# Kernel tuning notes

Hardware: AMD Instinct MI355X
Metric: run time of the kernel (lower is better)

The kernel has to match this reference:

```python
import jax, jax.numpy as jnp
from jax import lax
import numpy as np


D_MODEL = 1024
BATCH = 16
SEQ = 2048
DEPTH = 4

GRID_W = 64
CTX_LEN = 256
N_MIXERS = 4
EPS = 1e-6
ROPE_THETA = 10000.0
NEG_INF = -1e30
Q_BLOCK = 128
HEAD_DIM = 64
D_FF = -(-(8 * D_MODEL) // (3 * 256)) * 256
SWA_HEADS = D_MODEL // HEAD_DIM
SWA_KV_HEADS = 4
SWA_WINDOW = 128
NA_HEADS = D_MODEL // HEAD_DIM
NA_KH = 8
NA_KW = 16
NA_QCB = 16
NA_SLAB = 2 * NA_KW
POOL_WINDOWS = (2, 4, 8, 16)
POOL_GROUPS = len(POOL_WINDOWS)
POOL_DG = D_MODEL // POOL_GROUPS
MLA_HEADS = 16
MLA_NOPE = 64
MLA_ROPE = 32
MLA_V = 64
MLA_Q_RANK = 256
MLA_KV_RANK = 128


def n_layers_of(m):
    return len(range(m, DEPTH, N_MIXERS))


def rms_norm(x, g):
    xf = x.astype(jnp.float32)
    y = xf * lax.rsqrt(jnp.mean(xf * xf, axis=-1, keepdims=True) + EPS)
    return (y * g.astype(jnp.float32)).astype(x.dtype)


def modulate(x, g, shift, scale):
    return rms_norm(x, g) * (1 + scale) + shift


def rope_1d(x, pos):
    half = x.shape[-1] // 2
    freqs = ROPE_THETA ** (-jnp.arange(half, dtype=jnp.float32) / half)
    ang = pos.astype(jnp.float32)[:, None] * freqs[None, :]
    cos = jnp.cos(ang)[:, None, :]
    sin = jnp.sin(ang)[:, None, :]
    xf = x.astype(jnp.float32)
    x1, x2 = xf[..., :half], xf[..., half:]
    return jnp.concatenate([x1 * cos - x2 * sin, x1 * sin + x2 * cos], -1).astype(x.dtype)


def rope_2d_axial(x, length):
    t = jnp.arange(length)
    d = x.shape[-1] // 2
    return jnp.concatenate([rope_1d(x[..., :d], t // GRID_W), rope_1d(x[..., d:], t % GRID_W)], -1)


def softmax_f32(s, sink=None):
    if sink is None:
        return jax.nn.softmax(s, axis=-1)
    sink = jnp.broadcast_to(sink, s.shape[:-1] + (1,))
    return jax.nn.softmax(jnp.concatenate([s, sink], -1), axis=-1)[..., :-1]


def swiglu(h, w_gu, w_down):
    gu = h @ w_gu
    return (jax.nn.silu(gu[..., :D_FF]) * gu[..., D_FF:]) @ w_down


def swa_mixer(a_lat, a_ctx, w_qkv, g_q, g_k, sink, w_o, need_ctx):
    B, L, _ = a_lat.shape
    Lc = a_ctx.shape[1]
    Hq, Hk, dh = SWA_HEADS, SWA_KV_HEADS, HEAD_DIM
    G = Hq // Hk
    nq, nk = Hq * dh, Hk * dh
    scale = dh ** -0.5
    qkv = a_lat @ w_qkv
    q = rope_2d_axial(rms_norm(qkv[..., :nq].reshape(B, L, Hq, dh), g_q), L)
    k = rope_2d_axial(rms_norm(qkv[..., nq:nq + nk].reshape(B, L, Hk, dh), g_k), L)
    v = qkv[..., nq + nk:].reshape(B, L, Hk, dh)
    kv_c = a_ctx @ w_qkv[:, nq:]
    k_c = rms_norm(kv_c[..., :nk].reshape(B, Lc, Hk, dh), g_k)
    v_c = kv_c[..., nk:].reshape(B, Lc, Hk, dh)
    sink_g = sink.astype(jnp.float32).reshape(Hk, G)[None, :, :, None, None]
    nb = L // Q_BLOCK
    span = Q_BLOCK + 2 * SWA_WINDOW
    pad = ((0, 0), (SWA_WINDOW, SWA_WINDOW), (0, 0), (0, 0))
    k_p = jnp.pad(k, pad)
    v_p = jnp.pad(v, pad)
    q_blocks = jnp.moveaxis(q.reshape(B, nb, Q_BLOCK, Hk, G, dh), 1, 0)
    ctx_valid = jnp.ones((Q_BLOCK, Lc), bool)

    def block(args):
        b, q_b = args
        start = b * Q_BLOCK
        k_b = jnp.concatenate([lax.dynamic_slice_in_dim(k_p, start, span, 1), k_c], 1)
        v_b = jnp.concatenate([lax.dynamic_slice_in_dim(v_p, start, span, 1), v_c], 1)
        q_pos = start + jnp.arange(Q_BLOCK)
        k_pos = start - SWA_WINDOW + jnp.arange(span)
        valid = (jnp.abs(q_pos[:, None] - k_pos[None, :]) <= SWA_WINDOW) & (k_pos >= 0) & (k_pos < L)
        valid = jnp.concatenate([valid, ctx_valid], 1)
        s = jnp.einsum('bqhgd,bkhd->bhgqk', q_b, k_b, preferred_element_type=jnp.float32) * scale
        p = softmax_f32(jnp.where(valid, s, NEG_INF), sink_g).astype(v_b.dtype)
        return jnp.einsum('bhgqk,bkhd->bqhgd', p, v_b)

    o = lax.map(block, (jnp.arange(nb), q_blocks))
    y_lat = jnp.moveaxis(o, 0, 1).reshape(B, L, nq) @ w_o
    y_ctx = None
    if need_ctx:
        q_c = rms_norm((a_ctx @ w_qkv[:, :nq]).reshape(B, Lc, Hk, G, dh), g_q)
        s = jnp.einsum('bqhgd,bkhd->bhgqk', q_c, k_c, preferred_element_type=jnp.float32) * scale
        p = softmax_f32(s, sink_g).astype(v_c.dtype)
        y_ctx = jnp.einsum('bhgqk,bkhd->bqhgd', p, v_c).reshape(B, Lc, nq) @ w_o
    return y_lat, y_ctx


def na_mixer(a_lat, a_ctx, w_qkv, g_q, g_k, rpb, w_o, need_ctx):
    B, L, _ = a_lat.shape
    Lc = a_ctx.shape[1]
    H, dh = NA_HEADS, HEAD_DIM
    n = H * dh
    scale = dh ** -0.5
    rows = L // GRID_W
    kh = min(NA_KH, rows)
    qkv = a_lat @ w_qkv
    q = rms_norm(qkv[..., :n].reshape(B, rows, GRID_W, H, dh), g_q)
    k = rms_norm(qkv[..., n:2 * n].reshape(B, rows, GRID_W, H, dh), g_k)
    v = qkv[..., 2 * n:].reshape(B, rows, GRID_W, H, dh)
    kv_c = a_ctx @ w_qkv[:, n:]
    k_c = rms_norm(kv_c[..., :n].reshape(B, Lc, H, dh), g_k)
    v_c = kv_c[..., n:].reshape(B, Lc, H, dh)
    ncb = GRID_W // NA_QCB
    q_col = np.arange(GRID_W).reshape(ncb, NA_QCB)
    slab0 = [int(s) for s in np.clip(np.arange(ncb) * NA_QCB - NA_KW // 2, 0, GRID_W - NA_SLAB)]
    col_start = np.clip(q_col - NA_KW // 2, 0, GRID_W - NA_KW)
    key_col = np.asarray(slab0)[:, None] + np.arange(NA_SLAB)
    kc3 = key_col[:, None, :]
    col_valid = (kc3 >= col_start[..., None]) & (kc3 < col_start[..., None] + NA_KW)
    dc_idx = (np.clip(kc3 - q_col[..., None], -(NA_KW - 1), NA_KW - 1) + NA_KW - 1)[:, :, None, :]
    nkey = kh * NA_SLAB
    valid_lat = np.broadcast_to(col_valid[:, :, None, :], (ncb, NA_QCB, kh, NA_SLAB)).reshape(ncb, NA_QCB, nkey)
    valid = jnp.asarray(np.concatenate([valid_lat, np.ones((ncb, NA_QCB, Lc), bool)], -1))
    rpb_f = rpb.astype(jnp.float32)

    def slabs(t):
        return jnp.stack([t[:, :, s:s + NA_SLAB] for s in slab0], 1).reshape(B, ncb, nkey, H, dh)

    def row_step(args):
        r, q_r = args
        r0 = jnp.clip(r - kh // 2, 0, rows - kh)
        k_s = slabs(lax.dynamic_slice_in_dim(k, r0, kh, 1))
        v_s = slabs(lax.dynamic_slice_in_dim(v, r0, kh, 1))
        dr_idx = (r0 + jnp.arange(kh) - r + NA_KH - 1)[None, None, :, None]
        bias = rpb_f[:, dr_idx, dc_idx].reshape(H, ncb, NA_QCB, nkey)
        q_b = q_r.reshape(B, ncb, NA_QCB, H, dh)
        s_lat = jnp.einsum('bjqhd,bjkhd->bhjqk', q_b, k_s, preferred_element_type=jnp.float32) * scale + bias
        s_ctx = jnp.einsum('bjqhd,bkhd->bhjqk', q_b, k_c, preferred_element_type=jnp.float32) * scale
        p = softmax_f32(jnp.where(valid, jnp.concatenate([s_lat, s_ctx], -1), NEG_INF)).astype(v.dtype)
        o = (jnp.einsum('bhjqk,bjkhd->bjqhd', p[..., :nkey], v_s)
             + jnp.einsum('bhjqk,bkhd->bjqhd', p[..., nkey:], v_c))
        return o.reshape(B, GRID_W, H, dh)

    o = lax.map(row_step, (jnp.arange(rows), jnp.moveaxis(q, 1, 0)))
    y_lat = jnp.moveaxis(o, 0, 1).reshape(B, L, n) @ w_o
    y_ctx = None
    if need_ctx:
        q_c = rms_norm((a_ctx @ w_qkv[:, :n]).reshape(B, Lc, H, dh), g_q)
        s = jnp.einsum('bqhd,bkhd->bhqk', q_c, k_c, preferred_element_type=jnp.float32) * scale
        p = softmax_f32(s).astype(v_c.dtype)
        y_ctx = jnp.einsum('bhqk,bkhd->bqhd', p, v_c).reshape(B, Lc, n) @ w_o
    return y_lat, y_ctx


def multi_pool(h):
    B, L, _ = h.shape
    hf = h.astype(jnp.float32)
    cs = jnp.pad(lax.cumsum(hf, axis=1), ((0, 0), (1, 0), (0, 0)))
    t = jnp.arange(L)
    outs = []
    for g, w in enumerate(POOL_WINDOWS):
        lo = jnp.clip(t - w // 2, 0, L)
        hi = jnp.clip(t - w // 2 + w, 0, L)
        cg = cs[..., g * POOL_DG:(g + 1) * POOL_DG]
        outs.append((cg[:, hi] - cg[:, lo]) / (hi - lo).astype(jnp.float32)[None, :, None])
    return (jnp.concatenate(outs, -1) - hf).astype(h.dtype)


def pool_mixer(a_lat, a_ctx, w, b, scale, need_ctx):
    def mix(h):
        B, L, _ = h.shape
        p = multi_pool(h).reshape(B, L, POOL_GROUPS, POOL_DG)
        y = jnp.einsum('blgc,gcd->blgd', p, w) + b
        return y.reshape(B, L, D_MODEL) * scale
    return mix(a_lat), (mix(a_ctx) if need_ctx else None)


def mla_mixer(a_lat, a_ctx, w_a, g_cq, g_ckv, w_uq, w_ukv, g_q, g_k, w_o, need_ctx):
    H, dn, dr, dv = MLA_HEADS, MLA_NOPE, MLA_ROPE, MLA_V
    dqk = dn + dr
    qr = MLA_Q_RANK
    scale = dqk ** -0.5

    def queries(cq_raw):
        B_, L_, _ = cq_raw.shape
        c_q = rms_norm(cq_raw, g_cq)
        return rms_norm((c_q @ w_uq).reshape(B_, L_, H, dqk), g_q)

    def keys_values(kv_raw):
        B_, L_, _ = kv_raw.shape
        c_kv = rms_norm(kv_raw[..., :MLA_KV_RANK], g_ckv)
        k_r = jnp.broadcast_to(kv_raw[..., MLA_KV_RANK:][:, :, None, :], (B_, L_, H, dr))
        kv = (c_kv @ w_ukv).reshape(B_, L_, H, dn + dv)
        k = rms_norm(jnp.concatenate([kv[..., :dn], k_r], -1), g_k)
        return k, kv[..., dn:]

    def rope_part(t):
        return jnp.concatenate([t[..., :dn], rope_2d_axial(t[..., dn:], t.shape[1])], -1)

    B, L, _ = a_lat.shape
    Lc = a_ctx.shape[1]
    proj = a_lat @ w_a
    q = rope_part(queries(proj[..., :qr]))
    k, v = keys_values(proj[..., qr:])
    k = rope_part(k)
    if need_ctx:
        proj_c = a_ctx @ w_a
        q_c = queries(proj_c[..., :qr])
        kv_raw_c = proj_c[..., qr:]
    else:
        kv_raw_c = a_ctx @ w_a[:, qr:]
    k_c, v_c = keys_values(kv_raw_c)
    k_all = jnp.concatenate([k, k_c], 1)
    v_all = jnp.concatenate([v, v_c], 1)
    nb = L // Q_BLOCK
    q_blocks = jnp.moveaxis(q.reshape(B, nb, Q_BLOCK, H, dqk), 1, 0)

    def block(q_b):
        s = jnp.einsum('bqhd,bkhd->bhqk', q_b, k_all, preferred_element_type=jnp.float32) * scale
        p = softmax_f32(s).astype(v_all.dtype)
        return jnp.einsum('bhqk,bkhd->bqhd', p, v_all)

    o = lax.map(block, q_blocks)
    y_lat = jnp.moveaxis(o, 0, 1).reshape(B, L, H * dv) @ w_o
    y_ctx = None
    if need_ctx:
        s = jnp.einsum('bqhd,bkhd->bhqk', q_c, k_c, preferred_element_type=jnp.float32) * scale
        p = softmax_f32(s).astype(v_c.dtype)
        y_ctx = jnp.einsum('bhqk,bkhd->bqhd', p, v_c).reshape(B, Lc, H * dv) @ w_o
    return y_lat, y_ctx


def setup_inputs(seed: int = 0) -> dict:
    key = jax.random.key(seed)
    ks = iter(jax.random.split(key, 48))
# ... rest of the reference not shown
```

## Files before the change

### kernel.hip

```cpp
#include <hip/hip_runtime.h>
#include <hip/hip_cooperative_groups.h>
#include <cstdio>
#include <cstdint>
#include <cmath>
namespace cg = cooperative_groups;

namespace pg8 {
#define PG8_LAS __attribute__((address_space(3)))
typedef unsigned short bf16_t;
typedef short bf16x8 __attribute__((ext_vector_type(8)));
typedef float f32x4 __attribute__((ext_vector_type(4)));
typedef unsigned u32x4 __attribute__((ext_vector_type(4)));
constexpr int BM = 256, BK = 64, HALF = 128, HTB = HALF * BK * 2  , STAGE_BYTES = 8 * HTB, NXCD = 8, WGM = 8;

__host__ __device__ __forceinline__ int lds_byte(int r, int c) { const int st = (r >> 4) * 2 + (c >> 5), rr = r & 15, cc = c & 31, ob = rr * 64 + cc * 2; return st * 1024 + (ob ^ (((ob >> 9) & 1) << 5)); }
__host__ __device__ __forceinline__ void stage_rc(int b, int& R, int& C) { const int st = b / 1024, sb = b % 1024, swz = sb ^ (((sb >> 9) & 1) << 5); R = (st >> 1) * 16 + swz / 64; C = (st & 1) * 32 + (swz % 64) / 2; }
__host__ __device__ __forceinline__ int perm32(int rho) { const int n = rho >> 4, i = rho & 15; return 8 * (i >> 2) + 4 * n + (i & 3); }

struct Unit { int pm, pn; };
struct Gemm { const bf16_t* A; const bf16_t* Bt; int M, N, K, lda, ldb, akoff; };

struct StaticOrder {
    int nM, nN, nwg, G, c;
    __host__ __device__ void init(int M, int N, int G_, int c_) { nM = M / BM; nN = N / BM; nwg = nM * nN; G = G_; c = c_; }
// ... 127 lines not shown
        PG8_WAIT_V(4); PG8_BAR;
        PG8_STAGE(PG8_SB(1, 0), cB + kstep, voffB); PG8_STAGE(PG8_SA(1, 0), cA + kstep, voffA); PG8_STAGE(PG8_SB(1, 1), cB + hstepB + kstep, voffB);
        PG8_WAIT_V(6); PG8_BAR;
    }
    for (;;) {
        const bool has_next = S.next(ui + 1, nxt);
        const char* nA = has_next ? (const char*)g.A + (size_t)nxt.pm * tstepA + (size_t)nxt.pn * akoff : cA; const char* nB = has_next ? (const char*)g.Bt + (size_t)nxt.pn * tstepB : cB;
        for (int t = 0; t < nt; t += 2) {
            const bool last = (t == nt - 2);
            const char* a1 = cA + (size_t)(t + 1) * kstep;
            const char* a2 = last ? nA : cA + (size_t)(t + 2) * kstep; const char* b2 = last ? nB : cB + (size_t)(t + 2) * kstep;
            const char* a3 = a2 + kstep; const char* b3 = b2 + kstep;
            if (last && has_next) S.a_ready(nxt);
            if constexpr (SP2) {
            PG8_LDB(B0, 0, 0); PG8_LDB(B1, 0, 1); PG8_SCHED; PG8_LDA(At, 0, 0); PG8_STAGE(PG8_SA(1, 1), a1 + hstepA, voffA);
            PG8_WAIT_V(8); PG8_WAIT_L(0); PG8_BAR; PG8_MMA(0, 0, At, B0); PG8_MMA(0, 1, At, B1); PG8_BAR; PG8_SCHED;
            PG8_LDA(At, 0, 1); PG8_STAGE(PG8_SB(0, 0), b2, voffB); PG8_STAGE(PG8_SB(0, 1), b2 + hstepB, voffB); PG8_STAGE(PG8_SA(0, 0), a2, voffA);
            PG8_WAIT_V(8); PG8_WAIT_L(0); PG8_BAR; PG8_MMA(1, 0, At, B0); PG8_MMA(1, 1, At, B1); PG8_BAR; PG8_SCHED;
            PG8_LDB(B0, 1, 0); PG8_LDB(B1, 1, 1); PG8_SCHED; PG8_LDA(At, 1, 0); PG8_STAGE(PG8_SA(0, 1), a2 + hstepA, voffA);
            PG8_WAIT_V(8); PG8_WAIT_L(0); PG8_BAR; PG8_MMA(0, 0, At, B0); PG8_MMA(0, 1, At, B1); PG8_BAR; PG8_SCHED;
            PG8_LDA(At, 1, 1); PG8_STAGE(PG8_SB(1, 0), b3, voffB); PG8_STAGE(PG8_SB(1, 1), b3 + hstepB, voffB); PG8_STAGE(PG8_SA(1, 0), a3, voffA);
            PG8_WAIT_V(8); PG8_WAIT_L(0); PG8_BAR; PG8_MMA(1, 0, At, B0); PG8_MMA(1, 1, At, B1); PG8_BAR; PG8_SCHED;
            } else {
            PG8_LDB(B0, 0, 0); PG8_SCHED; PG8_LDA(At, 0, 0); PG8_STAGE(PG8_SA(1, 1), a1 + hstepA, voffA);
            PG8_WAIT_L(8); PG8_BAR; PG8_WAIT_L(0); PG8_MMA(0, 0, At, B0); PG8_BAR; PG8_SCHED;
            PG8_LDB(B1, 0, 1); PG8_STAGE(PG8_SB(0, 0), b2, voffB);
            PG8_BAR; PG8_WAIT_L(0); PG8_MMA(0, 1, At, B1); PG8_BAR;
            PG8_LDA(At, 0, 1); PG8_STAGE(PG8_SA(0, 0), a2, voffA);
            PG8_BAR; PG8_WAIT_L(0); PG8_MMA(1, 0, At, B0); PG8_BAR; PG8_SCHED;
            PG8_STAGE(PG8_SB(0, 1), b2 + hstepB, voffB);
            PG8_WAIT_V(6); PG8_BAR; PG8_MMA(1, 1, At, B1); PG8_BAR;
            PG8_LDB(B0, 1, 0); PG8_SCHED; PG8_LDA(At, 1, 0); PG8_STAGE(PG8_SA(0, 1), a2 + hstepA, voffA);
            PG8_WAIT_L(8); PG8_BAR; PG8_WAIT_L(0); PG8_MMA(0, 0, At, B0); PG8_BAR; PG8_SCHED;
            PG8_LDB(B1, 1, 1); PG8_STAGE(PG8_SB(1, 0), b3, voffB);
            PG8_BAR; PG8_WAIT_L(0); PG8_MMA(0, 1, At, B1); PG8_BAR;
            PG8_LDA(At, 1, 1); PG8_STAGE(PG8_SA(1, 0), a3, voffA);
            PG8_BAR; PG8_WAIT_L(0); PG8_MMA(1, 0, At, B0); PG8_BAR; PG8_SCHED;
            PG8_STAGE(PG8_SB(1, 1), b3 + hstepB, voffB);
            PG8_WAIT_V(6); PG8_BAR; PG8_MMA(1, 1, At, B1); PG8_BAR;
            }
        }
        if constexpr (ALIGN_EPI) { if (wr == 0) PG8_BAR; }
        if constexpr (!Epi::AFTER_DRAIN) { E(acc, cur, wr, wc, fr, fq); S.done(cur); }
        if (!has_next) break;
#pragma unroll
        for (int a = 0; a < 2; ++a)
#pragma unroll
            for (int b = 0; b < 2; ++b)
#pragma unroll
                for (int m = 0; m < 4; ++m)
#pragma unroll
                    for (int n = 0; n < 2; ++n) acc[a][b][m][n] = (f32x4){0.f, 0.f, 0.f, 0.f};
        cur = nxt; cA = nA; cB = nB; ++ui;
        if constexpr (ALIGN_EPI) { if (wr == 1) PG8_BAR; }
    }
    PG8_WAIT_V(0);
    if constexpr (!ALIGN_EPI) { if (wr == 0) PG8_BAR; }
    PG8_BAR;
    if constexpr (Epi::AFTER_DRAIN) { E.fused(acc, cur, wr, wc, fr, fq, lds, wid, lane); S.done(cur); }
#undef PG8_SA
#undef PG8_SB
#undef PG8_STAGE
#undef PG8_LDA
#undef PG8_LDB
#undef PG8_MMA
#undef PG8_WAIT_V
#undef PG8_WAIT_L
#undef PG8_BAR
#undef PG8_SCHED
}
}

using pg8::bf16_t; using pg8::bf16x8; using pg8::f32x4; using pg8::u32x4;
typedef float f32x16 __attribute__((ext_vector_type(16)));
typedef unsigned u32x2 __attribute__((ext_vector_type(2)));
#define LAS __attribute__((address_space(3)))
constexpr int DM = 1024, NBATCH = 16, SEQ = 2048, LAT = NBATCH * SEQ, CTXL = 256, NCTX = NBATCH * CTXL, MTOT = LAT + NCTX, DFF = 2816, MODLD = 6 * DM, NMODB = 17;
constexpr float EPS = 1e-6f, LOG2E = 1.4426950408889634f;
constexpr int NTHREADS = 512, NWAVES = 8;
constexpr int LDS_BYTES = 139264;

constexpr size_t MiB = 1u << 20;
constexpr size_t WS_MOD = 0;
constexpr size_t WS_W = 2 * MiB;
constexpr size_t SZ_WGU = (size_t)2 * DFF * DM * 2, SZ_WDN = (size_t)DM * DFF * 2;
constexpr size_t WS_WGU = WS_W, WS_WDN = WS_WGU + 4 * SZ_WGU;
constexpr size_t WS_SWA_QKV = WS_WDN + 4 * SZ_WDN, WS_SWA_WO = WS_SWA_QKV + (size_t)1536 * DM * 2;
constexpr size_t WS_NA_QKV = WS_SWA_WO + (size_t)DM * DM * 2, WS_NA_WO = WS_NA_QKV + (size_t)3072 * DM * 2;
constexpr size_t WS_POOL = WS_NA_WO + (size_t)DM * DM * 2;
constexpr size_t WS_MLA_WA = WS_POOL + (size_t)DM * 256 * 2, WS_MLA_WUQ = WS_MLA_WA + (size_t)512 * DM * 2, WS_MLA_WUKV = WS_MLA_WUQ + (size_t)1536 * 256 * 2;
constexpr size_t WS_MLA_WO = WS_MLA_WUKV + (size_t)2048 * 128 * 2, WS_W_END = WS_MLA_WO + (size_t)DM * DM * 2;
constexpr size_t WS_HC = 86 * MiB;
constexpr size_t WS_RA = 102 * MiB;
constexpr size_t WS_RO = WS_RA + 72 * MiB;
constexpr size_t WS_RB = WS_RO + 72 * MiB;
constexpr size_t WS_END = 507 * MiB;
static_assert(WS_W_END <= WS_HC, "weights fit");
static_assert(WS_RB + (size_t)MTOT * 3072 * 2 <= WS_END && WS_RB + (size_t)MTOT * DFF * 2 <= WS_END, "big region");
constexpr size_t WS_PROJ = WS_RO, WS_QR = WS_PROJ + (size_t)MTOT * 512 * 2, WS_KV = WS_QR + (size_t)LAT * 1536 * 2, WS_KR = WS_KV + (size_t)MTOT * 2048 * 2;
static_assert(WS_KR + (size_t)MTOT * 512 * 2 <= WS_END, "mla region");

__device__ __forceinline__ unsigned f2bf(float f) { unsigned u = __builtin_bit_cast(unsigned, f); return (u + 0x7fffu + ((u >> 16) & 1u)) >> 16; }
__device__ __forceinline__ unsigned pk2(float lo, float hi) { return f2bf(lo) | (f2bf(hi) << 16); }
__device__ __forceinline__ float bflo(unsigned w) { return __builtin_bit_cast(float, w << 16); }
__device__ __forceinline__ float bfhi(unsigned w) { return __builtin_bit_cast(float, w & 0xffff0000u); }
__device__ __forceinline__ float wave_sum(float v) {
#pragma unroll
    for (int o = 1; o < 64; o <<= 1) v += __shfl_xor(v, o);
    return v;
}

struct Args { const float* in[31]; float* out; unsigned char* ws; int ph_lo, ph_hi; };
typedef const __attribute__((address_space(4))) Args* KArgs;

__device__ __forceinline__ void transpose_item(const float* W, int K, int N, bf16_t* WT, int drow0, int k0, int n0, LAS float* scr, int lane) {
#pragma unroll 8
    for (int i = 0; i < 32; ++i) { const int kk = 2 * i + (lane >> 5); scr[kk * 33 + (lane & 31)] = W[(size_t)(k0 + kk) * N + n0 + (lane & 31)]; }
    asm volatile("s_waitcnt lgkmcnt(0)" ::: "memory");
    const int c = lane & 7;
#pragma unroll
    for (int j = 0; j < 4; ++j) { const int n = (lane >> 3) + 8 * j; const LAS float* s = scr + (8 * c) * 33 + n;
        u32x4 o; o.x = pk2(s[0 * 33], s[1 * 33]); o.y = pk2(s[2 * 33], s[3 * 33]); o.z = pk2(s[4 * 33], s[5 * 33]); o.w = pk2(s[6 * 33], s[7 * 33]);
        *(u32x4*)(WT + (size_t)(drow0 + n) * K + k0 + 8 * c) = o; }
    asm volatile("s_waitcnt lgkmcnt(0)" ::: "memory");
}
__device__ __forceinline__ void transpose_job(const float* W, int K, int N, bf16_t* WT, int map, int item, LAS float* scr, int lane) {
    const int nblk = N / 32, kb = item / nblk, nb = item % nblk, k0 = 64 * kb, n0 = 32 * nb;
    int drow0 = n0;
    if (map == 1) { const bool up = n0 >= DFF; const int j = up ? n0 - DFF : n0; drow0 = (j >> 7) * 256 + (up ? 128 : 0) + (j & 127); }
    transpose_item(W, K, N, WT, drow0, k0, n0, scr, lane);
}
__device__ __forceinline__ void prologue_phase(const int TID, KArgs a, LAS unsigned char* lds) {
    const int tid = TID, lane = tid & 63, wave = tid >> 6;
    unsigned char* ws = a->ws;
    LAS float* scr = (LAS float*)(lds + wave * 16384);
    const int gw = blockIdx.x * NWAVES + wave, NGW = gridDim.x * NWAVES;
    constexpr int I_GU = (DM / 64) * (2 * DFF / 32), I_DN = (DFF / 64) * (DM / 32), I_SQ = (DM / 64) * (1536 / 32), I_SQ2 = (DM / 64) * (DM / 32), I_NQ = (DM / 64) * (3072 / 32);
    constexpr int I_PL = (256 / 64) * (256 / 32), I_WA = (DM / 64) * (416 / 32), I_UQ = (256 / 64) * (1536 / 32), I_UKV = (128 / 64) * (2048 / 32);
    constexpr int NITEMS = 4 * I_GU + 4 * I_DN + I_SQ + I_SQ2 + I_NQ + I_SQ2 + 4 * I_PL + I_WA + I_UQ + I_UKV + I_SQ2;
    for (int it = gw; it < NITEMS; it += NGW) {
        int r = it;
        if (r < 4 * I_GU) { const int l = r / I_GU; transpose_job(a->in[8] + (size_t)l * DM * 2 * DFF, DM, 2 * DFF, (bf16_t*)(ws + WS_WGU + l * SZ_WGU), 1, r % I_GU, scr, lane); continue; } r -= 4 * I_GU;
        if (r < 4 * I_DN) { const int l = r / I_DN; transpose_job(a->in[9] + (size_t)l * DFF * DM, DFF, DM, (bf16_t*)(ws + WS_WDN + l * SZ_WDN), 0, r % I_DN, scr, lane); continue; } r -= 4 * I_DN;
        if (r < I_SQ) { transpose_job(a->in[10], DM, 1536, (bf16_t*)(ws + WS_SWA_QKV), 0, r, scr, lane); continue; } r -= I_SQ;
        if (r < I_SQ2) { transpose_job(a->in[14], DM, DM, (bf16_t*)(ws + WS_SWA_WO), 0, r, scr, lane); continue; } r -= I_SQ2;
        if (r < I_NQ) { transpose_job(a->in[15], DM, 3072, (bf16_t*)(ws + WS_NA_QKV), 0, r, scr, lane); continue; } r -= I_NQ;
        if (r < I_SQ2) { transpose_job(a->in[19], DM, DM, (bf16_t*)(ws + WS_NA_WO), 0, r, scr, lane); continue; } r -= I_SQ2;
        if (r < 4 * I_PL) { const int g = r / I_PL; transpose_job(a->in[20] + (size_t)g * 65536, 256, 256, (bf16_t*)(ws + WS_POOL) + (size_t)g * 65536, 0, r % I_PL, scr, lane); continue; } r -= 4 * I_PL;
        if (r < I_WA) { transpose_job(a->in[23], DM, 416, (bf16_t*)(ws + WS_MLA_WA), 0, r, scr, lane); continue; } r -= I_WA;
        if (r < I_UQ) { transpose_job(a->in[26], 256, 1536, (bf16_t*)(ws + WS_MLA_WUQ), 0, r, scr, lane); continue; } r -= I_UQ;
        if (r < I_UKV) { transpose_job(a->in[27], 128, 2048, (bf16_t*)(ws + WS_MLA_WUKV), 0, r, scr, lane); continue; } r -= I_UKV;
        transpose_job(a->in[30], DM, DM, (bf16_t*)(ws + WS_MLA_WO), 0, r, scr, lane);
    }
    { u32x4* z = (u32x4*)(ws + WS_MLA_WA + (size_t)416 * DM * 2); const int nz = 96 * DM * 2 / 16;
      for (int i = blockIdx.x * NTHREADS + tid; i < nz; i += gridDim.x * NTHREADS) z[i] = (u32x4){0u, 0u, 0u, 0u}; }
    __syncthreads();
    if ((int)blockIdx.x < 384) {
        LAS float* cond = (LAS float*)lds;
        LAS float* red = (LAS float*)(lds + 81920);
        for (int i = tid; i < NMODB * DM; i += NTHREADS) { const int b = i / DM, k = i % DM; const float v = b < 16 ? a->in[1][b * DM + k] : a->in[3][k];
            cond[k * 20 + b] = v / (1.0f + __expf(-v)); }
        __syncthreads();
        const int col = tid & 63, kg = tid >> 6;
        for (int u = blockIdx.x; u < 384; u += gridDim.x) {
            const int l = u / 96, cb = u % 96;
            const float* w = a->in[4] + (size_t)l * DM * MODLD + cb * 64 + col;
// ... 185 lines not shown
        __syncthreads();
        f32x16 o0, o1;
#pragma unroll
        for (int i = 0; i < 16; ++i) { o0[i] = 0.f; o1[i] = 0.f; }
        float m = -1e30f, l = 0.f;
        int r0w = rrow - 4; r0w = r0w < 0 ? 0 : (r0w > 24 ? 24 : r0w);
        int cs = qtok - 8; cs = cs < 0 ? 0 : (cs > 48 ? 48 : cs);
        for (int j = 0; j < NT; ++j) {
            if (j + 1 < NT) ATT_LOAD(j + 1);
            const int buf = j & 1;
            bool active = true, masked = false; int kr = 0, kstart = 0;
            if (MODE == 0 && j >= 4) { const int jj = jj_lo + (j - 4); masked = (jj == 0 || jj == 4); kstart = (lat0 - b * SEQ) + 64 * (j - 4); }
            if (MODE == 1 && j >= 4) { kr = R0 + (j - 4); active = (kr >= r0w && kr < r0w + 8); masked = true; }
            if (active) {
                const LAS unsigned char* kb = lds + buf * KBUF + r32 * KROWB + hi * 16;
                f32x16 s0, s1;
#pragma unroll
                for (int i = 0; i < 16; ++i) { s0[i] = 0.f; s1[i] = 0.f; }
#pragma unroll
                for (int ks = 0; ks < NKS; ++ks) { const bf16x8 a0 = *(const LAS bf16x8*)(kb + ks * 32), a1 = *(const LAS bf16x8*)(kb + 32 * KROWB + ks * 32);
                    s0 = __builtin_amdgcn_mfma_f32_32x32x16_bf16(a0, qf[ks], s0, 0, 0, 0); s1 = __builtin_amdgcn_mfma_f32_32x32x16_bf16(a1, qf[ks], s1, 0, 0, 0); }
                if (MODE == 0 && masked) { const int d0 = qtok - kstart - 4 * hi + 128;
#pragma unroll
                    for (int i = 0; i < 16; ++i) { const int c = (i & 3) + 8 * (i >> 2); if ((unsigned)(d0 - c) > 256u) s0[i] = -1e30f; if ((unsigned)(d0 - c - 32) > 256u) s1[i] = -1e30f; } }
                if (MODE == 1 && masked) { const LAS float* bp = btab + 64 + (kr - rrow + 7) * 31 + 15 - qtok + 4 * hi; const int e0 = 4 * hi - cs;
#pragma unroll
                    for (int i = 0; i < 16; ++i) { const int c = (i & 3) + 8 * (i >> 2);
                        s0[i] = (unsigned)(e0 + c) < 16u ? s0[i] + bp[c] : -1e30f; s1[i] = (unsigned)(e0 + c + 32) < 16u ? s1[i] + bp[c + 32] : -1e30f; } }
                float mx = fmaxf(s0[0], s1[0]);
#pragma unroll
                for (int i = 1; i < 16; ++i) mx = fmaxf(mx, fmaxf(s0[i], s1[i]));
                mx = fmaxf(mx, __shfl_xor(mx, 32));
                const float mn = fmaxf(m, mx), alpha = __builtin_amdgcn_exp2f(m - mn); m = mn;
                float ls = 0.f;
#pragma unroll
                for (int i = 0; i < 16; ++i) { s0[i] = __builtin_amdgcn_exp2f(s0[i] - mn); s1[i] = __builtin_amdgcn_exp2f(s1[i] - mn); ls += s0[i] + s1[i]; }
                l = l * alpha + ls;
#pragma unroll
                for (int i = 0; i < 16; ++i) { o0[i] *= alpha; o1[i] *= alpha; }
                bf16x8 pf[4];
#pragma unroll
                for (int s = 0; s < 4; ++s) { u32x4 w;
#pragma unroll
                    for (int e = 0; e < 4; ++e) { const int r = 8 * (s & 1) + 2 * e; w[e] = s < 2 ? pg8::cvt_pk_bf16(s0[r], s0[r + 1]) : pg8::cvt_pk_bf16(s1[r], s1[r + 1]); }
                    pf[s] = __builtin_bit_cast(bf16x8, w); }
                const LAS unsigned char* vb = lds + VOFF + buf * 8192 + vrd;
#pragma unroll
                for (int s = 0; s < 4; ++s) {
#pragma unroll
                    for (int dh = 0; dh < 2; ++dh) {
                        const v4i16_t lo = __builtin_amdgcn_ds_read_tr16_b64_v4i16((LAS v4i16_t*)(vb + dh * 4096 + s * 1024));
                        const v4i16_t hh = __builtin_amdgcn_ds_read_tr16_b64_v4i16((LAS v4i16_t*)(vb + dh * 4096 + s * 1024 + 512));
                        const bf16x8 vf = __builtin_shufflevector(lo, hh, 0, 1, 2, 3, 4, 5, 6, 7);
                        if (dh == 0) o0 = __builtin_amdgcn_mfma_f32_32x32x16_bf16(vf, pf[s], o0, 0, 0, 0); else o1 = __builtin_amdgcn_mfma_f32_32x32x16_bf16(vf, pf[s], o1, 0, 0, 0); } }
            }
            if (j + 1 < NT) ATT_STORE(buf ^ 1);
            __syncthreads();
        }
#undef ATT_TILE_ROW
#undef ATT_LOAD
#undef ATT_STORE
        l += __shfl_xor(l, 32);
        if (MODE == 0) l += __builtin_amdgcn_exp2f(a->in[13][head] * LOG2E - m);
        const float inv = 1.0f / l;
        bf16_t* op = Ob + (size_t)qrow * DM + head * 64 + 4 * hi;
#pragma unroll
        for (int g4 = 0; g4 < 4; ++g4) {
            u32x2 w0, w1; w0.x = pg8::cvt_pk_bf16(o0[4 * g4] * inv, o0[4 * g4 + 1] * inv); w0.y = pg8::cvt_pk_bf16(o0[4 * g4 + 2] * inv, o0[4 * g4 + 3] * inv);
            w1.x = pg8::cvt_pk_bf16(o1[4 * g4] * inv, o1[4 * g4 + 1] * inv); w1.y = pg8::cvt_pk_bf16(o1[4 * g4 + 2] * inv, o1[4 * g4 + 3] * inv);
            *(u32x2*)(op + 8 * g4) = w0; *(u32x2*)(op + 32 + 8 * g4) = w1; }
    }
}

enum Kind { K_PRO = 0, K_N1, K_G1, K_QKN, K_ATT, K_G2, K_N2, K_G3, K_G4, K_POOL, K_GPOOL, K_GPROJ, K_MLAN1, K_GUP, K_MLAN2 };
constexpr int NPHASES = 33;
__device__ __forceinline__ void decode_phase(int p, int& L, int& kind) {
    if (p == 0) { L = 0; kind = K_PRO; return; }
    if (p <= 16) { L = (p - 1) >> 3; kind = K_N1 + ((p - 1) & 7); return; }
    if (p <= 22) { L = 2; const int k = p - 17; kind = k == 0 ? K_N1 : k == 1 ? K_POOL : k == 2 ? K_GPOOL : k == 3 ? K_N2 : k == 4 ? K_G3 : K_G4; return; }
    L = 3; const int k = p - 23;
    kind = k == 0 ? K_N1 : k == 1 ? K_GPROJ : k == 2 ? K_MLAN1 : k == 3 ? K_GUP : k == 4 ? K_MLAN2 : k == 5 ? K_ATT : k == 6 ? K_G2 : k == 7 ? K_N2 : k == 8 ? K_G3 : K_G4;
}

__global__ void __launch_bounds__(NTHREADS) fwd_kernel(Args a_by_value) {
    extern __shared__ __attribute__((aligned(16))) unsigned char lds_raw[];
    LAS unsigned char* lds = (LAS unsigned char*)lds_raw;
    cg::grid_group grid = cg::this_grid();
    const int ph_lo = a_by_value.ph_lo, ph_hi = a_by_value.ph_hi;
    for (int p = ph_lo; p < ph_hi; ++p) {
        int L, kind; decode_phase(p, L, kind);
        KArgs a = (KArgs)__builtin_amdgcn_kernarg_segment_ptr(); asm volatile("" : "+s"(a));
        unsigned char* ws = a->ws;
        const float* MOD = (const float*)(ws + WS_MOD);
        float* HC = (float*)(ws + WS_HC);
        bf16_t* RA = (bf16_t*)(ws + WS_RA); bf16_t* RO = (bf16_t*)(ws + WS_RO); bf16_t* RB = (bf16_t*)(ws + WS_RB);
        int TID = threadIdx.x; asm volatile("" : "+v"(TID));
        const float* modL = MOD + (size_t)L * NMODB * MODLD;
        const int Mffn = L == 3 ? LAT : MTOT;
        if (kind == K_PRO) {
            prologue_phase(TID, a, lds);
        } else if (kind == K_N1 || kind == K_N2) {
            const bool first = kind == K_N1;
            const float* il = (L == 0 && first) ? a->in[0] : a->out; const float* ic = (L == 0 && first) ? a->in[2] : HC;
            norm_phase(TID, il, ic, first ? MTOT : Mffn, (first ? a->in[6] : a->in[7]) + L * DM, modL + (first ? 0 : 3 * DM), modL + (first ? DM : 4 * DM), RA);
        } else if (kind == K_G1 || kind == K_GPROJ || kind == K_GUP) {
            const int nrep = kind == K_GUP ? 2 : 1;
            for (int rep = 0; rep < nrep; ++rep) {
                pg8::Gemm g; pg8::EpiStore E;
                if (kind == K_G1) { const int N = L == 0 ? 1536 : 3072; g = pg8::Gemm{RA, (const bf16_t*)(ws + (L == 0 ? WS_SWA_QKV : WS_NA_QKV)), MTOT, N, DM, DM, DM, 0}; E = pg8::EpiStore{RB, N}; }
                else if (kind == K_GPROJ) { g = pg8::Gemm{RA, (const bf16_t*)(ws + WS_MLA_WA), MTOT, 512, DM, DM, DM, 0}; E = pg8::EpiStore{(bf16_t*)(ws + WS_PROJ), 512}; }
                else if (rep == 0) { g = pg8::Gemm{(const bf16_t*)(ws + WS_PROJ), (const bf16_t*)(ws + WS_MLA_WUQ), LAT, 1536, 256, 512, 256, 0}; E = pg8::EpiStore{(bf16_t*)(ws + WS_QR), 1536}; }
                else { g = pg8::Gemm{(const bf16_t*)(ws + WS_PROJ) + 256, (const bf16_t*)(ws + WS_MLA_WUKV), MTOT, 2048, 128, 512, 128, 0}; E = pg8::EpiStore{(bf16_t*)(ws + WS_KV), 2048}; }
                pg8::StaticOrder S; S.init(g.M, g.N, (int)gridDim.x, (int)blockIdx.x);
                pg8::gemm_phase<pg8::EpiStore, pg8::StaticOrder, true, true>(lds, g, S, E);
            }
        } else if (kind == K_G3) {
            pg8::Gemm g{RA, (const bf16_t*)(ws + WS_WGU + (size_t)L * SZ_WGU), Mffn, 2 * DFF, DM, DM, DM, 0};
            pg8::EpiSwiglu E{RB, DFF};
            pg8::StaticOrder S; S.init(g.M, g.N, (int)gridDim.x, (int)blockIdx.x);
            pg8::gemm_phase<pg8::EpiSwiglu, pg8::StaticOrder, true, true>(lds, g, S, E);
        } else if (kind == K_G2 || kind == K_GPOOL || kind == K_G4) {
            pg8::Gemm g; pg8::EpiResid E;
            E.first = (L == 0 && kind == K_G2) ? 1 : 0; E.pool = kind == K_GPOOL ? 1 : 0; E.mod_byte = (unsigned)WS_MOD; E.hc_byte = (unsigned)WS_HC;
            E.gate_off = L * NMODB * MODLD + (kind == K_G4 ? 5 * DM : 2 * DM);
            if (kind == K_G2) { const size_t wo = L == 0 ? WS_SWA_WO : L == 1 ? WS_NA_WO : WS_MLA_WO; g = pg8::Gemm{L == 3 ? RA : RO, (const bf16_t*)(ws + wo), Mffn, DM, DM, DM, DM, 0}; }
            else if (kind == K_GPOOL) { g = pg8::Gemm{RO, (const bf16_t*)(ws + WS_POOL), MTOT, DM, 256, DM, 256, 256}; }
            else { g = pg8::Gemm{RB, (const bf16_t*)(ws + WS_WDN + (size_t)L * SZ_WDN), Mffn, DM, DFF, DFF, DFF, 0}; }
            pg8::StaticOrder S; S.init(g.M, g.N, (int)gridDim.x, (int)blockIdx.x);
            pg8::gemm_phase<pg8::EpiResid, pg8::StaticOrder, true, true>(lds, g, S, E);
        } else if (kind == K_QKN) {
            if (L == 0) qknorm_phase(TID, RB, 1536, 16, 4, a->in[11], a->in[12], true, 0.125f * LOG2E, lds);
            else qknorm_phase(TID, RB, 3072, 16, 16, a->in[16], a->in[17], false, 0.125f * LOG2E, lds);
        } else if (kind == K_ATT) {
            if (L == 0) attn_phase<0>(TID, a, lds); else if (L == 1) attn_phase<1>(TID, a, lds); else attn_phase<2>(TID, a, lds);
        } else if (kind == K_POOL) {
            pool_phase(TID, RA, RO);
        } else if (kind == K_MLAN1) {
            mlanorm1_phase(TID, (bf16_t*)(ws + WS_PROJ), a->in[24], a->in[25]);
        } else if (kind == K_MLAN2) {
            mlanorm2_phase(TID, (bf16_t*)(ws + WS_QR), (bf16_t*)(ws + WS_KV), (const bf16_t*)(ws + WS_PROJ), (bf16_t*)(ws + WS_KR), a->in[28], a->in[29], 0.10206207261596577f * LOG2E, lds);
        }
        if (p + 1 < ph_hi) grid.sync();
    }
}

#ifndef MK_PER_PHASE
#define MK_PER_PHASE 0
#endif
extern "C" void kernel_launch(void* const* d_in, const int* in_sizes, int n_in, void* d_out, int out_size, void* d_ws, size_t ws_size, hipStream_t stream) {
    static int grid = 0;
    if (grid == 0) {
        if (n_in != 31 || in_sizes[0] != LAT * DM || out_size != LAT * DM || ws_size < WS_END) { fprintf(stderr, "kernel_launch: unexpected shapes (n_in %d, in0 %d, out %d, ws %zu < %zu)\n", n_in, n_in > 0 ? in_sizes[0] : -1, out_size, ws_size, (size_t)WS_END); grid = -1; return; }
        int dev = 0, cus = 0, per_cu = 0;
        if (hipGetDevice(&dev) != hipSuccess || hipDeviceGetAttribute(&cus, hipDeviceAttributeMultiprocessorCount, dev) != hipSuccess) { fprintf(stderr, "kernel_launch: device query failed\n"); grid = -1; return; }
        if (hipFuncSetAttribute((const void*)fwd_kernel, hipFuncAttributeMaxDynamicSharedMemorySize, LDS_BYTES) != hipSuccess) { fprintf(stderr, "kernel_launch: hipFuncSetAttribute failed\n"); grid = -1; return; }
        if (hipOccupancyMaxActiveBlocksPerMultiprocessor(&per_cu, (const void*)fwd_kernel, NTHREADS, LDS_BYTES) != hipSuccess || per_cu < 1) { fprintf(stderr, "kernel_launch: occupancy query says %d blocks per CU\n", per_cu); per_cu = 1; }
        (void)hipGetLastError();
        grid = cus * (per_cu > 1 ? 1 : per_cu);
    }
    if (grid < 0) return;
    Args a{};
    for (int i = 0; i < 31; ++i) a.in[i] = (const float*)d_in[i];
    a.out = (float*)d_out; a.ws = (unsigned char*)d_ws;
#if MK_PER_PHASE
    for (int p = 0; p < NPHASES; ++p) { a.ph_lo = p; a.ph_hi = p + 1; hipLaunchKernelGGL(fwd_kernel, dim3(grid), dim3(NTHREADS), LDS_BYTES, stream, a); }
#else
    a.ph_lo = 0; a.ph_hi = NPHASES;
    void* args[] = {&a};
    hipError_t e = hipLaunchCooperativeKernel((const void*)fwd_kernel, dim3(grid), dim3(NTHREADS), args, LDS_BYTES, stream);
    if (e != hipSuccess) fprintf(stderr, "kernel_launch: cooperative launch failed: %s (grid %d)\n", hipGetErrorString(e), grid);
#endif
}
```

Measured before the change: 6.322 ms.

## Replace cooperative grid.sync with hierarchical per-XCD atomic barrier

```diff
diff --git a/kernel.hip b/kernel.hip
--- a/kernel.hip
+++ b/kernel.hip
@@ -233,6 +233,7 @@
 
 constexpr size_t MiB = 1u << 20;
 constexpr size_t WS_MOD = 0;
+constexpr size_t WS_CTL = 1835008;
 constexpr size_t WS_W = 2 * MiB;
 constexpr size_t SZ_WGU = (size_t)2 * DFF * DM * 2, SZ_WDN = (size_t)DM * DFF * 2;
 constexpr size_t WS_WGU = WS_W, WS_WDN = WS_WGU + 4 * SZ_WGU;
@@ -584,11 +585,93 @@
     kind = k == 0 ? K_N1 : k == 1 ? K_GPROJ : k == 2 ? K_MLAN1 : k == 3 ? K_GUP : k == 4 ? K_MLAN2 : k == 5 ? K_ATT : k == 6 ? K_G2 : k == 7 ? K_N2 : k == 8 ? K_G3 : K_G4;
 }
 
+#define XB_TMO      128
+#define XB_XCNT(j)  (256  + 64 * (j))
+#define XB_XSUB(j)  (1280 + 64 * (j))
+#define XB_XGEN(j)  (2304 + 64 * (j))
+#define XB_TOP      3328
+#define XB_TOPGEN   3392
+#define XCD_BAR_WORDS 3456
+#define XB_SPIN_CAP (1u << 18)
+
+__device__ __forceinline__ unsigned xb_ld(unsigned* p)              { return __hip_atomic_load(p, __ATOMIC_RELAXED, __HIP_MEMORY_SCOPE_AGENT); }
+__device__ __forceinline__ unsigned xb_add(unsigned* p, unsigned v) { return __hip_atomic_fetch_add(p, v, __ATOMIC_RELAXED, __HIP_MEMORY_SCOPE_AGENT); }
+__device__ __forceinline__ unsigned xb_xcc_id() { return (unsigned)__builtin_amdgcn_s_getreg((3 << 11) | 20) & 0xFu; }
+#define XB_SPIN(cond, bar) do { unsigned _sp = 0; while (cond) { __builtin_amdgcn_s_sleep(1); \
+    if ((++_sp & 255u) == 0u) { if (xb_ld(&(bar)[XB_TMO])) break; if (_sp > XB_SPIN_CAP) { atomicAdd(&(bar)[XB_TMO], 1u); break; } } } } while (0)
+
+struct XcdBarrier {
+    unsigned* bar; unsigned x;
+    volatile LAS unsigned* st;
+};
+
+__device__ __forceinline__ XcdBarrier xcd_barrier_post(unsigned* bar, volatile LAS unsigned* st) {
+    XcdBarrier b; b.bar = bar; b.x = xb_xcc_id(); b.st = st;
+    if (threadIdx.x == 0) (void)xb_add(&bar[XB_XCNT(b.x)], 1u);
+    return b;
+}
+__device__ __forceinline__ void xcd_barrier_complete(unsigned* bar, unsigned x, unsigned& nloc, unsigned& nx) {
+    const unsigned G = gridDim.x * gridDim.y * gridDim.z;
+    unsigned sum, cnt, mine, sp = 0u;
+    for (;;) {
+        sum = 0u; cnt = 0u; mine = 0u;
+#pragma unroll
+        for (unsigned j = 0; j < 16; ++j) { const unsigned c = xb_ld(&bar[XB_XCNT(j)]); sum += c; cnt += (c > 0u) ? 1u : 0u; mine = (j == x) ? c : mine; }
+        if (sum == G) break;
+        __builtin_amdgcn_s_sleep(1);
+        if ((++sp & 255u) == 0u) { if (xb_ld(&bar[XB_TMO])) break; if (sp > XB_SPIN_CAP) { atomicAdd(&bar[XB_TMO], 1u); break; } }
+    }
+    nloc = mine > 0u ? mine : 1u; nx = cnt > 0u ? cnt : 1u;
+}
+
+__device__ __forceinline__ void xcd_barrier(const XcdBarrier& b) {
+    asm volatile("s_waitcnt vmcnt(0)" ::: "memory");
+    __syncthreads();
+    if (threadIdx.x == 0) {
+        unsigned* bar = b.bar;
+        __builtin_amdgcn_s_waitcnt(0);
+        unsigned nloc = b.st[0], nx = b.st[1];
+        if (nloc == 0u) { xcd_barrier_complete(bar, b.x, nloc, nx); b.st[0] = nloc; b.st[1] = nx; }
+        const unsigned old = xb_add(&bar[XB_XSUB(b.x)], 1u);
+        const unsigned gen = old / nloc;
+        if (old + 1u == (gen + 1u) * nloc) {
+            __builtin_amdgcn_fence(__ATOMIC_RELEASE, "agent");
+            asm volatile("s_waitcnt vmcnt(0)" ::: "memory");
+            const unsigned og = xb_add(&bar[XB_TOP], 1u);
+            const unsigned tg = og / nx;
+            if (og + 1u == (tg + 1u) * nx) xb_add(&bar[XB_TOPGEN], 1u);
+            else XB_SPIN(xb_ld(&bar[XB_TOPGEN]) == tg, bar);
+            __builtin_amdgcn_fence(__ATOMIC_ACQUIRE, "agent");
+            xb_add(&bar[XB_XGEN(b.x)], 1u);
+            asm volatile("s_waitcnt vmcnt(0)" ::: "memory");
+        } else {
+            XB_SPIN(xb_ld(&bar[XB_XGEN(b.x)]) == gen, bar);
+            __builtin_amdgcn_fence(__ATOMIC_ACQUIRE, "agent");
+            asm volatile("s_waitcnt vmcnt(0)" ::: "memory");
+        }
+    }
+    __syncthreads();
+}
+
+#ifndef PROBE_KIND
+#define PROBE_KIND -1
+#endif
+#ifndef PROBE_N
+#define PROBE_N 0
+#endif
+#ifndef PROBE_SYNC
+#define PROBE_SYNC 0
+#endif
 __global__ void __launch_bounds__(NTHREADS) fwd_kernel(Args a_by_value) {
     extern __shared__ __attribute__((aligned(16))) unsigned char lds_raw[];
     LAS unsigned char* lds = (LAS unsigned char*)lds_raw;
     cg::grid_group grid = cg::this_grid();
     const int ph_lo = a_by_value.ph_lo, ph_hi = a_by_value.ph_hi;
+    volatile LAS unsigned* MISC = (volatile LAS unsigned*)(lds + 131072);
+    if (threadIdx.x < 4) MISC[threadIdx.x] = 0u;
+    __syncthreads();
+    const XcdBarrier xbar = xcd_barrier_post((unsigned*)(a_by_value.ws + WS_CTL), MISC);
+    if (ph_hi > 4096) grid.sync();
     for (int p = ph_lo; p < ph_hi; ++p) {
         int L, kind; decode_phase(p, L, kind);
         KArgs a = (KArgs)__builtin_amdgcn_kernarg_segment_ptr(); asm volatile("" : "+s"(a));
@@ -599,6 +682,9 @@
         int TID = threadIdx.x; asm volatile("" : "+v"(TID));
         const float* modL = MOD + (size_t)L * NMODB * MODLD;
         const int Mffn = L == 3 ? LAT : MTOT;
+        const int nrun = (kind == PROBE_KIND) ? 1 + PROBE_N : 1;
+        for (int run = 0; run < nrun; ++run) {
+        if (run > 0) xcd_barrier(xbar);
         if (kind == K_PRO) {
             prologue_phase(TID, a, lds);
         } else if (kind == K_N1 || kind == K_N2) {
@@ -642,7 +728,8 @@
         } else if (kind == K_MLAN2) {
             mlanorm2_phase(TID, (bf16_t*)(ws + WS_QR), (bf16_t*)(ws + WS_KV), (const bf16_t*)(ws + WS_PROJ), (bf16_t*)(ws + WS_KR), a->in[28], a->in[29], 0.10206207261596577f * LOG2E, lds);
         }
-        if (p + 1 < ph_hi) grid.sync();
+        }
+        if (p + 1 < ph_hi) { xcd_barrier(xbar); for (int e = 0; e < PROBE_SYNC; ++e) xcd_barrier(xbar); }
     }
 }
 
@@ -668,6 +755,7 @@
     for (int p = 0; p < NPHASES; ++p) { a.ph_lo = p; a.ph_hi = p + 1; hipLaunchKernelGGL(fwd_kernel, dim3(grid), dim3(NTHREADS), LDS_BYTES, stream, a); }
 #else
     a.ph_lo = 0; a.ph_hi = NPHASES;
+    if (hipMemsetAsync((char*)d_ws + WS_CTL, 0, 16384, stream) != hipSuccess) { fprintf(stderr, "kernel_launch: memset of the barrier words failed\n"); return; }
     void* args[] = {&a};
     hipError_t e = hipLaunchCooperativeKernel((const void*)fwd_kernel, dim3(grid), dim3(NTHREADS), args, LDS_BYTES, stream);
     if (e != hipSuccess) fprintf(stderr, "kernel_launch: cooperative launch failed: %s (grid %d)\n", hipGetErrorString(e), grid);
```

After: 5.780 ms. 8.6% less time.
